# Optimization experiments

Measured on AMD Instinct MI355X. Metric: run time of the kernel, lower is better.

The kernel has to match this reference:

```python
import math
import jax
import jax.numpy as jnp
from jax import lax
import numpy as np

D_MODEL = 1024
BATCH = 2
SEQ = 8192
DEPTH = 2
DEC_BATCH = 16
DEC_SEQ = 4096

BRANCH_W = 512
N_BRANCH = 4
RWKV_HEADS = 8
RWKV_HD = 64
W_LORA = 64
A_LORA = 64
G_LORA = 128
DIFF_HEADS = 4
DIFF_HD = 64
DIFF_VD = 128
ROPE_DIM = DIFF_HD // 4
ROPE_THETA = 500000.0
Q_BLOCK = 128
FNET_GROUPS = 4
FNET_GD = BRANCH_W // FNET_GROUPS
POOL_GROUPS = 4
POOL_GD = BRANCH_W // POOL_GROUPS
POOL_WINDOWS = (2, 4, 8, 16)
D_FF = 2816
LN_EPS = 1e-5
LNX_EPS = 64e-5
RMS_EPS = 1e-5

RWKV_COLS = 3 * BRANCH_W + 2 * W_LORA + 2 * A_LORA + G_LORA
DIFF_COLS = 2 * DIFF_HEADS * 2 * DIFF_HD + DIFF_HEADS * DIFF_VD
FNET_COLS = BRANCH_W
POOL_COLS = BRANCH_W
GATE_COLS = N_BRANCH * D_MODEL
OFF_DIFF = RWKV_COLS
OFF_FNET = OFF_DIFF + DIFF_COLS
OFF_POOL = OFF_FNET + FNET_COLS
OFF_GATE = OFF_POOL + POOL_COLS
N_IN = OFF_GATE + GATE_COLS


def layer_norm(x, g=None, b=None, eps=LN_EPS):
    xf = x.astype(jnp.float32)
    mu = jnp.mean(xf, axis=-1, keepdims=True)
    var = jnp.mean(jnp.square(xf - mu), axis=-1, keepdims=True)
    y = (xf - mu) * lax.rsqrt(var + eps)
    if g is not None:
        y = y * g.astype(jnp.float32) + b.astype(jnp.float32)
    return y.astype(x.dtype)


def swiglu(h, w_in, w_out):
    u = h @ w_in
    a, b = jnp.split(u, 2, axis=-1)
    return (jax.nn.silu(a) * b) @ w_out


def centred_shift(t):
    tp = jnp.pad(t, ((0, 0), (1, 1), (0, 0)))
    return 0.5 * (tp[:, :-2] + tp[:, 2:])


def wkv7_scan(r, w, k, v, kk, a, reverse):
    B, S, H, N = r.shape
    tm = lambda t: jnp.swapaxes(t, 0, 1)

    def step(state, inp):
        r_t, w_t, k_t, v_t, kk_t, a_t = inp
        sa = jnp.einsum('bhvk,bhk->bhv', state, -kk_t)
        state = (state * w_t[:, :, None, :]
                 + sa[..., None] * (kk_t * a_t)[:, :, None, :]
                 + v_t[..., None] * k_t[:, :, None, :])
        y = jnp.einsum('bhvk,bhk->bhv', state, r_t)
        return state, y

    s0 = jnp.zeros((B, H, N, N), jnp.float32)
    _, ys = lax.scan(step, s0, (tm(r), tm(w), tm(k), tm(v), tm(kk), tm(a)), reverse=reverse)
    return tm(ys)


def rwkv7_mixer(p, mu, w0, w2, a0, a2, g2, k_k, k_a, r_k, lnx_g, lnx_b):
    dt = p.dtype
    B, S, _ = p.shape
    p = p.astype(jnp.float32)
    p = p + (centred_shift(p) - p) * mu
    sizes = (BRANCH_W, BRANCH_W, BRANCH_W, W_LORA, W_LORA, A_LORA, A_LORA)
    r, k, v, w1f, w1b, a1f, a1b, g1 = jnp.split(p, list(np.cumsum(sizes)), axis=-1)
    heads = lambda t: t.reshape(B, S, RWKV_HEADS, RWKV_HD)
    kk = heads(k * k_k)
    kk = kk / jnp.maximum(jnp.sqrt(jnp.sum(kk * kk, axis=-1, keepdims=True)), 1e-12)
    y = 0.0
    k_sum = 0.0
    for d, (w1, a1) in enumerate(((w1f, a1f), (w1b, a1b))):
        w_log = -jax.nn.softplus(-(w0[d] + jnp.tanh(w1) @ w2[d])) - 0.5
        decay = jnp.exp(-jnp.exp(w_log))
        a = jax.nn.sigmoid(a0[d] + a1 @ a2[d])
        k_d = k * (1.0 + (a - 1.0) * k_a)
        y = y + wkv7_scan(heads(r), heads(decay), heads(k_d), heads(v), kk, heads(a), reverse=(d == 1))
        k_sum = k_sum + k_d
    ym = jnp.mean(y, axis=-1, keepdims=True)
    yv = jnp.mean(jnp.square(y - ym), axis=-1, keepdims=True)
    y = ((y - ym) * lax.rsqrt(yv + LNX_EPS)).reshape(B, S, BRANCH_W) * lnx_g + lnx_b
    bonus = jnp.sum(heads(r * (0.5 * k_sum) * r_k), axis=-1, keepdims=True) * heads(v)
    y = y + bonus.reshape(B, S, BRANCH_W)
    g = jax.nn.sigmoid(g1) @ g2
    return (y * g).astype(dt)


def rope_tables(S):
    inv = ROPE_THETA ** (-jnp.arange(0, ROPE_DIM, 2, dtype=jnp.float32) / ROPE_DIM)
    ang = jnp.arange(S, dtype=jnp.float32)[:, None] * inv[None, :]
    return jnp.cos(ang), jnp.sin(ang)


def apply_partial_rope(x, cos, sin):
    half = ROPE_DIM // 2
    c = cos[None, :, None, None, :]
    s = sin[None, :, None, None, :]
    xr = x[..., :ROPE_DIM].astype(jnp.float32)
    x1, x2 = xr[..., :half], xr[..., half:]
    rot = jnp.concatenate([x1 * c - x2 * s, x1 * s + x2 * c], axis=-1).astype(x.dtype)
    return jnp.concatenate([rot, x[..., ROPE_DIM:]], axis=-1)


def diff_attention(p, lam, norm_g, lam_init):
    B, S, _ = p.shape
    H = DIFF_HEADS
    nq = H * 2 * DIFF_HD
    q = p[..., :nq].reshape(B, S, H, 2, DIFF_HD)
    k = p[..., nq:2 * nq].reshape(B, S, H, 2, DIFF_HD)
    v = p[..., 2 * nq:].reshape(B, S, H, DIFF_VD)
    cos, sin = rope_tables(S)
    q = apply_partial_rope(q, cos, sin)
    k = apply_partial_rope(k, cos, sin)
    q = q.transpose(0, 2, 3, 1, 4) * (DIFF_HD ** -0.5)
    k = k.transpose(0, 2, 3, 1, 4)
    v = v.transpose(0, 2, 1, 3)
    lf = lam.astype(jnp.float32)
    lam_full = jnp.exp(jnp.sum(lf[0] * lf[1])) - jnp.exp(jnp.sum(lf[2] * lf[3])) + lam_init
    nb = S // Q_BLOCK
    qb = q.reshape(B, H, 2, nb, Q_BLOCK, DIFF_HD).transpose(3, 0, 1, 2, 4, 5)

    def attend(qblk):
        s = jnp.einsum('bhjqd,bhjkd->bhjqk', qblk, k, preferred_element_type=jnp.float32)
        pr = jax.nn.softmax(s, axis=-1)
        a = pr[:, :, 0] - lam_full * pr[:, :, 1]
        return jnp.einsum('bhqk,bhkv->bhqv', a.astype(v.dtype), v)

    o = lax.map(attend, qb)
    o = o.transpose(1, 0, 3, 2, 4).reshape(B, S, H, DIFF_VD).astype(jnp.float32)
    o = o * lax.rsqrt(jnp.mean(o * o, axis=-1, keepdims=True) + RMS_EPS) * norm_g * (1.0 - lam_init)
    return o.reshape(B, S, H * DIFF_VD).astype(p.dtype)


def fourier_mixer(p):
    B, S, _ = p.shape
    xg = p.reshape(B, S, FNET_GROUPS, FNET_GD).astype(jnp.float32)
    f = jnp.fft.fftn(xg, axes=(1, 3), norm='ortho').real
    return f.reshape(B, S, FNET_COLS).astype(p.dtype)


def pool_mixer(p, scale):
    B, S, _ = p.shape
    xg = p.reshape(B, S, POOL_GROUPS, POOL_GD).astype(jnp.float32)
    cs = jnp.concatenate([jnp.zeros((B, 1, POOL_GROUPS, POOL_GD), jnp.float32), jnp.cumsum(xg, axis=1)], axis=1)
    half = jnp.array([w // 2 for w in POOL_WINDOWS], jnp.int32)[None, :]
    t = jnp.arange(S, dtype=jnp.int32)[:, None]
    lo = jnp.clip(t - half, 0, S)
    hi = jnp.clip(t + half, 0, S)
    gi = jnp.arange(POOL_GROUPS, dtype=jnp.int32)[None, :]
    win_sum = cs[:, hi, gi, :] - cs[:, lo, gi, :]
    count = (hi - lo).astype(jnp.float32)[None, :, :, None]
    pooled = win_sum / count - xg
    return (pooled.reshape(B, S, POOL_COLS) * scale).astype(p.dtype)


def encoder_layer(x, c, lam_init, ada_w, ada_b, ln_g, ln_b, ffa_w_in, ffa_w_out, ffb_w_in, ffb_w_out,
                  w_in, rwkv_mu, rwkv_w0, rwkv_w2, rwkv_a0, rwkv_a2, rwkv_g2, rwkv_kk, rwkv_ka, rwkv_rk,
                  rwkv_lnx_g, rwkv_lnx_b, diff_lam, diff_norm_g, pool_scale, w_branch, w_out):
    B, S, D = x.shape
    alpha = (2.0 * DEPTH) ** 0.25
    mod = (jax.nn.silu(c) @ ada_w + ada_b).reshape(B, 9, 1, D)

    def modulate(t, j):
        return layer_norm(t) * (1.0 + mod[:, 3 * j + 1]) + mod[:, 3 * j]

    def post(t, update, j):
        return layer_norm(alpha * t + (1.0 + mod[:, 3 * j + 2]) * update, ln_g[j], ln_b[j])

    x = post(x, 0.5 * swiglu(modulate(x, 0), ffa_w_in, ffa_w_out), 0)
    h = modulate(x, 1)
    p = h @ w_in
    y_rwkv = rwkv7_mixer(p[..., :OFF_DIFF], rwkv_mu, rwkv_w0, rwkv_w2, rwkv_a0, rwkv_a2, rwkv_g2,
                         rwkv_kk, rwkv_ka, rwkv_rk, rwkv_lnx_g, rwkv_lnx_b)
    y_diff = diff_attention(p[..., OFF_DIFF:OFF_FNET], diff_lam, diff_norm_g, lam_init)
    y_fnet = fourier_mixer(p[..., OFF_FNET:OFF_POOL])
    y_pool = pool_mixer(p[..., OFF_POOL:OFF_GATE], pool_scale)
    gates = jax.nn.sigmoid(p[..., OFF_GATE:].astype(jnp.float32)).astype(x.dtype).reshape(B, S, N_BRANCH, D)
    branches = jnp.stack([y_rwkv, y_diff, y_fnet, y_pool], axis=2)
    proj = jnp.einsum('bsnc,ncd->bsnd', branches, w_branch)
    merged = jnp.sum(gates * proj, axis=2)
    x = post(x, merged @ w_out, 1)
    x = post(x, 0.5 * swiglu(modulate(x, 2), ffb_w_in, ffb_w_out), 2)
    return x


def setup_inputs(seed: int = 0) -> dict:
    key = jax.random.key(seed)
    ks = jax.random.split(key, 32)
    f32 = jnp.float32
    nrm = lambda k, shape, s: jax.random.normal(k, shape, f32) * s
    beta = (8.0 * DEPTH) ** -0.25
    D = D_MODEL
    return {
        'x_prompt': nrm(ks[0], (BATCH, SEQ, D), 1.0),
        'x_sample': nrm(ks[1], (DEC_BATCH, DEC_SEQ, D), 1.0),
        'c_prompt': nrm(ks[2], (BATCH, D), 1.0),
        'c_sample': nrm(ks[3], (DEC_BATCH, D), 1.0),
        'ada_w': nrm(ks[4], (DEPTH, D, 9 * D), 0.1 * D ** -0.5),
        'ada_b': nrm(ks[5], (DEPTH, 9 * D), 0.01),
        'ln_g': 1.0 + nrm(ks[6], (DEPTH, 3, D), 0.05),
        'ln_b': nrm(ks[7], (DEPTH, 3, D), 0.02),
        'ffa_w_in': nrm(ks[8], (DEPTH, D, 2 * D_FF), D ** -0.5),
        'ffa_w_out': nrm(ks[9], (DEPTH, D_FF, D), beta * D_FF ** -0.5),
        'ffb_w_in': nrm(ks[10], (DEPTH, D, 2 * D_FF), D ** -0.5),
        'ffb_w_out': nrm(ks[11], (DEPTH, D_FF, D), beta * D_FF ** -0.5),
        'w_in': nrm(ks[12], (DEPTH, D, N_IN), D ** -0.5),
        'rwkv_mu': jax.random.uniform(ks[13], (DEPTH, RWKV_COLS), f32),
        'rwkv_w0': nrm(ks[14], (DEPTH, 2, BRANCH_W), 0.5),
        'rwkv_w2': nrm(ks[15], (DEPTH, 2, W_LORA, BRANCH_W), 0.5 * W_LORA ** -0.5),
        'rwkv_a0': nrm(ks[16], (DEPTH, 2, BRANCH_W), 0.3),
        'rwkv_a2': nrm(ks[17], (DEPTH, 2, A_LORA, BRANCH_W), 0.5 * A_LORA ** -0.5),
        'rwkv_g2': nrm(ks[18], (DEPTH, G_LORA, BRANCH_W), G_LORA ** -0.5),
        'rwkv_kk': 0.85 + nrm(ks[19], (DEPTH, BRANCH_W), 0.05),
        'rwkv_ka': 1.0 + nrm(ks[20], (DEPTH, BRANCH_W), 0.05),
        'rwkv_rk': nrm(ks[21], (DEPTH, BRANCH_W), 0.3),
        'rwkv_lnx_g': 1.0 + nrm(ks[22], (DEPTH, BRANCH_W), 0.05),
        'rwkv_lnx_b': nrm(ks[23], (DEPTH, BRANCH_W), 0.02),
        'diff_lam': nrm(ks[24], (DEPTH, 4, DIFF_HD), 0.1),
        'diff_norm_g': 1.0 + nrm(ks[25], (DEPTH, DIFF_VD), 0.05),
        'pool_scale': 1.0 + nrm(ks[26], (DEPTH, POOL_COLS), 0.1),
        'w_branch': nrm(ks[27], (DEPTH, N_BRANCH, BRANCH_W, D), BRANCH_W ** -0.5),
        'w_out': nrm(ks[28], (DEPTH, D, D), beta * D ** -0.5),
    }

# ... rest of the reference not shown
```

## Files before the change

kernel.hip:

```cpp
#include <hip/hip_runtime.h>
#include <hip/hip_cooperative_groups.h>
#include <cstdio>
#include <cstdint>
namespace cg = cooperative_groups;

typedef unsigned short bf16_t;
typedef _Float16 f16;
typedef short bf16x8 __attribute__((ext_vector_type(8)));
typedef float f32x4 __attribute__((ext_vector_type(4)));
typedef unsigned u32x4 __attribute__((ext_vector_type(4)));
typedef unsigned u32x2 __attribute__((ext_vector_type(2)));

#ifndef ONE_LAUNCH
#define ONE_LAUNCH 1
#endif
#ifndef PROBE_MASK
#define PROBE_MASK 0
#endif

constexpr int TP = 40960;
constexpr int NPASS = 2;
constexpr int NSEQ = 9;
constexpr int MT = TP / 128;
constexpr int N_IN_FULL = 8576;
constexpr float ALPHA = 1.41421356237f;

constexpr size_t OW_FA_IN = 0, OW_FA_OUT = 5767168, OW_FB_IN = 8650752, OW_FB_OUT = 14417920, OW_WIN = 17301504,
                 OW_WBR = 26083328, OW_WOUT = 28180480, OW_W2T = 29229056, OW_A2T = 29294592, OW_G2T = 29360128, WL_TOTAL = 29425664;
constexpr size_t WS_W = 0, WS_TW = 117702656, WS_MOD = 117735424, WS_HMOD = 119062528, WS_R = 202948608, WS_INVN = 1062780928, WS_CTR = 1064091648;
constexpr size_t R_RAW = 0, R_LIN = 157286400, R_WA = 188743680, R_G = 356515840, R_Q = 398458880, R_K = 440401920, R_VT = 482344960,
                 R_YFB = 524288000, R_ZC = 608174080, R_POOLP = 650117120, R_YB = 692060160, R_ACT = 0, R_MERGED = 0;
constexpr size_t SZ512 = (size_t)TP * 512;

struct Params { const float* in[29]; float* out; unsigned char* ws; };
struct Ctx { int tid, bid, nblk, wave_s; };
__device__ __forceinline__ int tid_now(int wave_s, int z) { return wave_s * 64 + (int)__builtin_amdgcn_mbcnt_hi(~0u, __builtin_amdgcn_mbcnt_lo(~0u, (unsigned)z)); }
typedef const float* const __attribute__((address_space(4)))* ptrtab_t;
struct PV { ptrtab_t tab; float* out; unsigned char* ws;
    __device__ __forceinline__ const float* inp(int i) const { return tab[i]; } };
constexpr int NT = 512, NWV = 8;
extern __shared__ __attribute__((aligned(16))) unsigned char dyn_smem[];
constexpr int LDS_BYTES = 131072;

__device__ __forceinline__ bf16_t f2bf(float f) { unsigned u = __float_as_uint(f); u += 0x7fffu + ((u >> 16) & 1u); return (bf16_t)(u >> 16); }
__device__ __forceinline__ float bf2f(bf16_t b) { return __uint_as_float(((unsigned)b) << 16); }
__device__ __forceinline__ unsigned pack2bf(float a, float b) { return (unsigned)f2bf(a) | ((unsigned)f2bf(b) << 16); }
__device__ __forceinline__ float wsum(float v) {
#pragma unroll
    for (int o = 32; o > 0; o >>= 1) v += __shfl_xor(v, o);
    return v;
}
__device__ __forceinline__ float sigmoidf_(float x) { return 1.0f / (1.0f + __expf(-x)); }
template <int CTRL> __device__ __forceinline__ float dppf(float v) { return __int_as_float(__builtin_amdgcn_update_dpp(0, __float_as_int(v), CTRL, 0xF, 0xF, true)); }
__device__ __forceinline__ float red8(float v) { v += dppf<0xB1>(v); v += dppf<0x4E>(v); v += dppf<0x141>(v); return v; }

__device__ __forceinline__ int grow_of(int pass, int lt) { return lt < 8192 ? pass * 8192 + lt : 16384 + pass * 32768 + (lt - 8192); }
__device__ __forceinline__ int brow_of(int pass, int lt) { return lt < 8192 ? pass : 2 + pass * 8 + ((lt - 8192) >> 12); }
__device__ __forceinline__ int pos_of(int lt) { return lt < 8192 ? lt : ((lt - 8192) & 4095); }
__device__ __forceinline__ int seqbase_of(int sq) { return sq == 0 ? 0 : 8192 + (sq - 1) * 4096; }
__device__ __forceinline__ int seqlen_of(int sq) { return sq == 0 ? 8192 : 4096; }

__device__ __forceinline__ bf16_t* wl(const PV& P, int layer) { return (bf16_t*)(P.ws + WS_W) + (size_t)layer * WL_TOTAL; }

template <int NJ, bool SWAP>
__device__ __forceinline__ void gemm_core(const Ctx& C, f32x4 (&acc)[4][NJ], const bf16_t* __restrict__ A, int lda, const bf16_t* __restrict__ B, int ldb, int K, unsigned char* smem) {
    const int tid = C.tid & 255, lane = tid & 63, wave = tid >> 6, wm = wave >> 1, wn = wave & 1, fr = lane & 15, fq = lane >> 4;
    smem += (C.tid >> 8) * 36864;
    u32x4 ra[4], rb[NJ];
#pragma unroll
    for (int i = 0; i < 4; ++i)
#pragma unroll
        for (int j = 0; j < NJ; ++j) acc[i][j] = (f32x4){0.f, 0.f, 0.f, 0.f};
    const int lrow = tid >> 3, lkc = (tid & 7) * 8;
#pragma unroll
    for (int i = 0; i < 4; ++i) ra[i] = *(const u32x4*)(A + (size_t)(lrow + 32 * i) * lda + lkc);
#pragma unroll
    for (int i = 0; i < NJ; ++i) rb[i] = *(const u32x4*)(B + (size_t)(lrow + 32 * i) * ldb + lkc);
    for (int k0 = 0; k0 < K; k0 += 64) {
        __syncthreads();
#pragma unroll
        for (int i = 0; i < 4; ++i) *(u32x4*)(smem + (lrow + 32 * i) * 144 + lkc * 2) = ra[i];
#pragma unroll
        for (int i = 0; i < NJ; ++i) *(u32x4*)(smem + 18432 + (lrow + 32 * i) * 144 + lkc * 2) = rb[i];
        __syncthreads();
        if (k0 + 64 < K) {
#pragma unroll
            for (int i = 0; i < 4; ++i) ra[i] = *(const u32x4*)(A + (size_t)(lrow + 32 * i) * lda + k0 + 64 + lkc);
#pragma unroll
            for (int i = 0; i < NJ; ++i) rb[i] = *(const u32x4*)(B + (size_t)(lrow + 32 * i) * ldb + k0 + 64 + lkc);
        }
#pragma unroll
        for (int ks = 0; ks < 2; ++ks) {
            bf16x8 af[4], bfr[NJ];
#pragma unroll
            for (int i = 0; i < 4; ++i) af[i] = *(const bf16x8*)(smem + (wm * 64 + i * 16 + fr) * 144 + (ks * 32 + fq * 8) * 2);
#pragma unroll
            for (int j = 0; j < NJ; ++j) bfr[j] = *(const bf16x8*)(smem + 18432 + (wn * NJ * 16 + j * 16 + fr) * 144 + (ks * 32 + fq * 8) * 2);
#pragma unroll
            for (int i = 0; i < 4; ++i)
#pragma unroll
                for (int j = 0; j < NJ; ++j)
                    acc[i][j] = SWAP ? __builtin_amdgcn_mfma_f32_16x16x32_bf16(bfr[j], af[i], acc[i][j], 0, 0, 0)
                                     : __builtin_amdgcn_mfma_f32_16x16x32_bf16(af[i], bfr[j], acc[i][j], 0, 0, 0);
        }
    }
}


namespace g256 {
constexpr int BK = 64, HALF = 128, HT = HALF * BK;
__device__ __forceinline__ int lds_byte(int r, int c) { int st = (r >> 4) * 2 + (c >> 5), rr = r & 15, cc = c & 31, ob = rr * 64 + cc * 2; return st * 1024 + (ob ^ (((ob >> 9) & 1) << 5)); }
__device__ __forceinline__ void stage_rc(unsigned b, unsigned& R, unsigned& Cc) { const unsigned st = b >> 10, sb = b & 1023u, swz = sb ^ (((sb >> 9) & 1u) << 5); R = (st >> 1) * 16u + (swz >> 6); Cc = (st & 1u) * 32u + ((swz & 63u) >> 1); }
}
__device__ __forceinline__ void gemm256(const Ctx& C, f32x4 (&acc)[2][2][4][2], const bf16_t* __restrict__ A, const bf16_t* __restrict__ Bt, const int K, const int brow, const int bcol) {
// ... 427 lines not shown
        const f32x4 m4 = *(const f32x4*)(mu + col);
        const float wm = pos > 0 ? 0.5f : 0.f, wp = pos < S - 1 ? 0.5f : 0.f;
        float o[4];
#pragma unroll
        for (int r = 0; r < 4; ++r) {
            const float p = (float)p0[r];
            float v = p + (wm * (float)pm[r] + wp * (float)pp[r] - p) * m4[r];
            if (c < 128) v = 1.0f - 2.0f / (__expf(2.0f * v) + 1.0f);
            else if (c >= 256) v = sigmoidf_(v);
            o[r] = v;
        }
        u32x2 w; w.x = pack2bf(o[0], o[1]); w.y = pack2bf(o[2], o[3]);
        *(u32x2*)(lin + (size_t)lt * 384 + c) = w;
    }
    for (int e = gid; e < TP * 128; e += gsz) {
        const int lt = e >> 7, c = (e & 127) * 4, g = c >> 7, half = 1 << g;
        const int pos = pos_of(lt), S = lt < 8192 ? 8192 : 4096;
        const int lo = max(pos - half, 0), hi = min(pos + half, S);
        const f16* base = poolp + (size_t)(lt - pos) * 512 + c;
        float s0 = 0.f, s1 = 0.f, s2 = 0.f, s3 = 0.f;
#pragma unroll
        for (int o = -8; o < 8; ++o) {
            const int tt = pos + o;
            const bool in = (o >= -half) && (o < half) && tt >= 0 && tt < S;
            if (in) { const f16x4_t v = *(const f16x4_t*)(base + (size_t)tt * 512); s0 += (float)v[0]; s1 += (float)v[1]; s2 += (float)v[2]; s3 += (float)v[3]; }
        }
        const f16x4_t x = *(const f16x4_t*)(base + (size_t)pos * 512);
        const f32x4 ps = *(const f32x4*)(pscale + c);
        const float ic = 1.0f / (float)(hi - lo);
        u32x2 w; w.x = pack2bf((s0 * ic - (float)x[0]) * ps[0], (s1 * ic - (float)x[1]) * ps[1]); w.y = pack2bf((s2 * ic - (float)x[2]) * ps[2], (s3 * ic - (float)x[3]) * ps[3]);
        *(u32x2*)(ypool + (size_t)lt * 512 + c) = w;
    }
    {
        float* invn = (float*)(P.ws + WS_INVN);
        const float* k_k = P.inp(19) + (size_t)layer * 512;
        const int lane = C.tid & 63, wave = C.tid >> 6;
        for (int lt = C.bid * NWV + wave; lt < TP; lt += C.nblk * NWV) {
            const int pos = pos_of(lt), S = lt < 8192 ? 8192 : 4096;
            float ss[8];
#pragma unroll
            for (int h = 0; h < 8; ++h) {
                const int c = h * 64 + lane;
                const float k = shiftv(raw, lt, pos, S, 512 + c, mu[512 + c]) * k_k[c];
                ss[h] = k * k;
            }
#pragma unroll
            for (int h = 0; h < 8; ++h) ss[h] = wsum(ss[h]);
            if (lane < 8) {
                float sel = ss[0];
#pragma unroll
                for (int h = 1; h < 8; ++h) sel = lane == h ? ss[h] : sel;
                invn[(size_t)lt * 8 + lane] = 1.0f / fmaxf(sqrtf(sel), 1e-12f);
            }
        }
    }
}

__device__ __forceinline__ void lora_phase(const Ctx& C, const PV& P, int layer, unsigned char* smem) {
    unsigned char* R = P.ws + WS_R;
    const bf16_t* lin = (const bf16_t*)(R + R_LIN); f16* wa = (f16*)(R + R_WA); f16* gbuf = (f16*)(R + R_G);
    const bf16_t* W = wl(P, layer);
    const int lane = C.tid & 63, wave = (C.tid >> 6) & 3, wm = wave >> 1, wn = wave & 1, fr = lane & 15, fq = lane >> 4;
    for (int t2 = C.bid; t2 < 5 * MT * 2; t2 += C.nblk) {
        const int t = t2 * 2 + (C.tid >> 8);
        const int which = t / (MT * 4), tt = t % (MT * 4), tm = tt >> 2, tn = tt & 3;
        const bf16_t* Bt; int K, acol; const float* bias = nullptr; f16* dst;
        if (which < 2) { Bt = W + OW_W2T + (size_t)which * 512 * 64; K = 64; acol = which * 64; bias = P.inp(14) + (size_t)(layer * 2 + which) * 512; dst = wa + (size_t)which * SZ512; }
        else if (which < 4) { const int d = which - 2; Bt = W + OW_A2T + (size_t)d * 512 * 64; K = 64; acol = 128 + d * 64; bias = P.inp(16) + (size_t)(layer * 2 + d) * 512; dst = wa + (size_t)which * SZ512; }
        else { Bt = W + OW_G2T; K = 128; acol = 256; dst = gbuf; }
        f32x4 acc[4][4];
        gemm_core<4, true>(C, acc, lin + (size_t)tm * 128 * 384 + acol, 384, Bt + (size_t)tn * 128 * K, K, K, smem);
#pragma unroll
        for (int i = 0; i < 4; ++i) {
            const int lt = tm * 128 + wm * 64 + i * 16 + fr;
#pragma unroll
            for (int jn = 0; jn < 4; ++jn) {
                const int n = tn * 128 + wn * 64 + jn * 16 + fq * 4;
                typedef f16 f16x4 __attribute__((ext_vector_type(4)));
                f16x4 h;
#pragma unroll
                for (int r = 0; r < 4; ++r) {
                    float v = acc[i][jn][r];
                    if (which < 2) {
                        const float z = bias[n + r] + v, nz = -z;
                        const float sp = fmaxf(nz, 0.f) + log1pf(expf(-fabsf(nz)));
                        v = expf(-expf(-sp - 0.5f));
                    } else if (which < 4) { v = 1.0f / (1.0f + expf(-(bias[n + r] + v))); }
                    h[r] = (f16)v;
                }
                *(f16x4*)(dst + (size_t)lt * 512 + n) = h;
            }
        }
    }
}

__device__ __forceinline__ void attn_items(const Ctx& C, const PV& P, int layer, int ctr_idx, unsigned char* smem) {
    unsigned char* R = P.ws + WS_R;
    const bf16_t* Qall = (const bf16_t*)(R + R_Q); const bf16_t* Kall = (const bf16_t*)(R + R_K); const bf16_t* Vall = (const bf16_t*)(R + R_VT);
    bf16_t* ydiff = (bf16_t*)(R + R_YB) + 1 * SZ512;
    const int tid = C.tid, lane = tid & 63, wave = tid >> 6, comp = wave & 1, rg = wave >> 1, fr = lane & 15, fq = lane >> 4;
    const float lam_init = layer == 0 ? 0.2f : (0.8f - 0.6f * 0.7408182206817179f);
    float lam_full;
    {
        const float* lm = P.inp(24) + (size_t)layer * 256;
        float s1 = 0.f, s2 = 0.f;
        for (int i = 0; i < 64; ++i) { s1 += lm[i] * lm[64 + i]; s2 += lm[128 + i] * lm[192 + i]; }
        lam_full = expf(s1) - expf(s2) + lam_init;
    }
    const float* normg = P.inp(25) + (size_t)layer * 128;
    unsigned* ctr = (unsigned*)(P.ws + WS_CTR) + ctr_idx;
    volatile unsigned* bc = (volatile unsigned*)(smem + 131056);
    for (;;) {
        __syncthreads();
        if (tid == 0) *bc = atomicAdd(ctr, 1u);
        __syncthreads();
        const int item = (int)*bc;
        if (item >= 1280) break;
        int sq, h, qb;
        if (item < 256) { sq = 0; h = item >> 6; qb = item & 63; } else { const int i2 = item - 256; sq = 1 + (i2 >> 7); h = (i2 >> 5) & 3; qb = i2 & 31; }
        const int lt0 = seqbase_of(sq), S = seqlen_of(sq);
        const bf16_t* Qb = Qall + (size_t)lt0 * 512; const bf16_t* Kb = Kall + (size_t)lt0 * 512; const bf16_t* Vb = Vall + (size_t)lt0 * 512 + (size_t)h * 128 * S;
        const int q0 = qb * 128 + rg * 32;
        bf16x8 bq[2][2];
#pragma unroll
        for (int qs = 0; qs < 2; ++qs)
#pragma unroll
            for (int ks = 0; ks < 2; ++ks) bq[qs][ks] = *(const bf16x8*)(Qb + ((size_t)(h * 2 + comp) * S + q0 + qs * 16 + fr) * 64 + ks * 32 + fq * 8);
        float m_run[2] = {-1e30f, -1e30f}, l_run[2] = {0.f, 0.f};
        f32x4 O[8][2];
#pragma unroll
        for (int a = 0; a < 8; ++a) { O[a][0] = (f32x4){0.f, 0.f, 0.f, 0.f}; O[a][1] = (f32x4){0.f, 0.f, 0.f, 0.f}; }
        u32x4 rk[2], rv[2];
        const int lrow = tid >> 3, lkc = (tid & 7) * 8;
#pragma unroll
        for (int i = 0; i < 2; ++i) {
            const int row = lrow + 64 * i, cm = row >> 6, key = row & 63;
            rk[i] = *(const u32x4*)(Kb + ((size_t)(h * 2 + cm) * S + key) * 64 + lkc);
            rv[i] = *(const u32x4*)(Vb + (size_t)row * S + lkc);
        }
        for (int kt0 = 0; kt0 < S; kt0 += 64) {
            __syncthreads();
#pragma unroll
            for (int i = 0; i < 2; ++i) {
                const int row = lrow + 64 * i;
                *(u32x4*)(smem + row * 144 + lkc * 2) = rk[i];
                *(u32x4*)(smem + 18432 + row * 144 + lkc * 2) = rv[i];
            }
            __syncthreads();
            if (kt0 + 64 < S) {
#pragma unroll
                for (int i = 0; i < 2; ++i) {
                    const int row = lrow + 64 * i, cm = row >> 6, key = row & 63;
                    rk[i] = *(const u32x4*)(Kb + ((size_t)(h * 2 + cm) * S + kt0 + 64 + key) * 64 + lkc);
                    rv[i] = *(const u32x4*)(Vb + (size_t)row * S + kt0 + 64 + lkc);
                }
            }
            f32x4 st[4][2];
#pragma unroll
            for (int t = 0; t < 4; ++t) {
                st[t][0] = (f32x4){0.f, 0.f, 0.f, 0.f}; st[t][1] = (f32x4){0.f, 0.f, 0.f, 0.f};
#pragma unroll
                for (int ks = 0; ks < 2; ++ks) {
                    const bf16x8 kf = *(const bf16x8*)(smem + (comp * 64 + t * 16 + fr) * 144 + (ks * 32 + fq * 8) * 2);
                    st[t][0] = __builtin_amdgcn_mfma_f32_16x16x32_bf16(kf, bq[0][ks], st[t][0], 0, 0, 0);
                    st[t][1] = __builtin_amdgcn_mfma_f32_16x16x32_bf16(kf, bq[1][ks], st[t][1], 0, 0, 0);
                }
            }
            bf16x8 pb[2][2];
#pragma unroll
            for (int qs = 0; qs < 2; ++qs) {
// ... 214 lines not shown
                f32x2 acc2 = s[0] * kk2[0];
#pragma unroll
                for (int j = 1; j < KT / 2; ++j) acc2 = __builtin_elementwise_fma(s[j], kk2[j], acc2);
                float sa = acc2[0] + acc2[1];
                sa += dppf<0xB1>(sa); sa += dppf<0x4E>(sa); sa += dppf<0x141>(sa);
                if (TPR == 16) sa += dppf<0x140>(sa);
                sa = -sa;
                const f32x2 sa2 = (f32x2){sa, sa}, vv2 = (f32x2){vv, vv};
                f32x2 y2 = (f32x2){0.f, 0.f};
#pragma unroll
                for (int j = 0; j < KT / 2; ++j) {
                    s[j] = __builtin_elementwise_fma(s[j], w2[j], __builtin_elementwise_fma(sa2, b2[j], vv2 * kd2[j]));
                    y2 = __builtin_elementwise_fma(s[j], r2[j], y2);
                }
                float y = y2[0] + y2[1];
                y += dppf<0xB1>(y); y += dppf<0x4E>(y);
                yv[i] = y;
            }
            if ((q & 3) == 0) {
#pragma unroll
                for (int i = 0; i < CH; ++i) ybuf[i * 128 + row * YP + (q >> 2)] = yv[i];
            }
        }
        if (cix + 1 < nch) stage((cix + 1) * CH, smem + ((cix + 1) & 1) * 32768);
        __syncthreads();
        {
            const float* ybuf = (const float*)(buf + 24576);
#pragma unroll
            for (int j = 0; j < NV; ++j) {
                const int i = (ROWS == 32) ? (tid >> 5) : ((tid >> 6) + 8 * j), rr = vr, tstep = cix * CH + i, t = d == 0 ? tstep : S - 1 - tstep;
                float y = 0.f;
#pragma unroll
                for (int p = 0; p < YP; ++p) y += ybuf[i * 128 + rr * YP + p];
                ydst[(size_t)(lt0 + t) * 512 + h * 64 + row0 + rr] = (f16)y;
            }
        }
    }
    __syncthreads();
}

__device__ __forceinline__ void finish_phase(const Ctx& C, const PV& P, int layer) {
    unsigned char* R = P.ws + WS_R;
    const f16* raw = (const f16*)(R + R_RAW); const f16* wa = (const f16*)(R + R_WA); const f16* gbuf = (const f16*)(R + R_G); const f16* yfb = (const f16*)(R + R_YFB);
    bf16_t* yr = (bf16_t*)(R + R_YB);
    const float* mu = P.inp(13) + (size_t)layer * 1920; const float* k_a = P.inp(20) + (size_t)layer * 512; const float* r_k = P.inp(21) + (size_t)layer * 512;
    const float* lg = P.inp(22) + (size_t)layer * 512; const float* lb = P.inp(23) + (size_t)layer * 512;
    const int lane = C.tid & 63, wave = C.tid >> 6, c = lane * 8;
    for (int lt = C.bid * NWV + wave; lt < TP; lt += C.nblk * NWV) {
        const int pos = pos_of(lt), S = lt < 8192 ? 8192 : 4096;
        const size_t rm = (size_t)(pos > 0 ? lt - 1 : lt) * 1920, r0 = (size_t)lt * 1920, rp = (size_t)(pos < S - 1 ? lt + 1 : lt) * 1920;
        const float wm = pos > 0 ? 0.5f : 0.f, wp = pos < S - 1 ? 0.5f : 0.f;
        const f16x8_t rA = *(const f16x8_t*)(raw + rm + c), rB = *(const f16x8_t*)(raw + r0 + c), rC = *(const f16x8_t*)(raw + rp + c);
        const f16x8_t kA = *(const f16x8_t*)(raw + rm + 512 + c), kB = *(const f16x8_t*)(raw + r0 + 512 + c), kC = *(const f16x8_t*)(raw + rp + 512 + c);
        const f16x8_t vA = *(const f16x8_t*)(raw + rm + 1024 + c), vB = *(const f16x8_t*)(raw + r0 + 1024 + c), vC = *(const f16x8_t*)(raw + rp + 1024 + c);
        const f16x8_t af = *(const f16x8_t*)(wa + 2 * SZ512 + (size_t)lt * 512 + c), ab = *(const f16x8_t*)(wa + 3 * SZ512 + (size_t)lt * 512 + c);
        const f16x8_t gg = *(const f16x8_t*)(gbuf + (size_t)lt * 512 + c);
        const f16x8_t yF = *(const f16x8_t*)(yfb + (size_t)lt * 512 + c), yB = *(const f16x8_t*)(yfb + SZ512 + (size_t)lt * 512 + c);
        float y[8], vv[8], bsum = 0.f, ysum = 0.f;
#pragma unroll
        for (int j = 0; j < 8; ++j) {
            const float r_ = (float)rB[j], k_ = (float)kB[j], v_ = (float)vB[j];
            const float r = r_ + (wm * (float)rA[j] + wp * (float)rC[j] - r_) * mu[c + j];
            const float k = k_ + (wm * (float)kA[j] + wp * (float)kC[j] - k_) * mu[512 + c + j];
            vv[j] = v_ + (wm * (float)vA[j] + wp * (float)vC[j] - v_) * mu[1024 + c + j];
            const float ka = k_a[c + j];
            const float ksum = k * (1.f + ((float)af[j] - 1.f) * ka) + k * (1.f + ((float)ab[j] - 1.f) * ka);
            bsum += r * (0.5f * ksum) * r_k[c + j];
            y[j] = (float)yF[j] + (float)yB[j]; ysum += y[j];
        }
        const float ym = red8(ysum) * (1.0f / 64.0f);
        float q = 0.f;
#pragma unroll
        for (int j = 0; j < 8; ++j) { const float dy = y[j] - ym; q += dy * dy; }
        const float rs = rsqrtf(red8(q) * (1.0f / 64.0f) + 64e-5f);
        const float bonus = red8(bsum);
        float o[8];
#pragma unroll
        for (int j = 0; j < 8; ++j) o[j] = ((y[j] - ym) * rs * lg[c + j] + lb[c + j] + bonus * vv[j]) * (float)gg[j];
        u32x4 w; w.x = pack2bf(o[0], o[1]); w.y = pack2bf(o[2], o[3]); w.z = pack2bf(o[4], o[5]); w.w = pack2bf(o[6], o[7]);
        *(u32x4*)(yr + (size_t)lt * 512 + c) = w;
    }
}

__device__ __forceinline__ void merge_phase(const Ctx& C, const PV& P, int layer, unsigned char* smem) {
    unsigned char* R = P.ws + WS_R;
    const bf16_t* hmod = (const bf16_t*)(P.ws + WS_HMOD); const bf16_t* yb = (const bf16_t*)(R + R_YB); bf16_t* merged = (bf16_t*)(R + R_MERGED);
    const bf16_t* W = wl(P, layer);
    const int lane = C.tid & 63, wave = (C.tid >> 6) & 3, wm = wave >> 1, wn = wave & 1, fr = lane & 15, fq = lane >> 4;
    for (int t2 = C.bid; t2 < MT * 8; t2 += C.nblk) {
        const int t = t2 * 2 + (C.tid >> 8);
        const int tm = t >> 4, tn = t & 15;
        f32x4 m[4][2];
#pragma unroll
        for (int i = 0; i < 4; ++i) { m[i][0] = (f32x4){0.f, 0.f, 0.f, 0.f}; m[i][1] = (f32x4){0.f, 0.f, 0.f, 0.f}; }
        for (int n = 0; n < 4; ++n) {
            f32x4 ag[4][2], ap[4][2];
            gemm_core<2, true>(C, ag, hmod + (size_t)tm * 128 * 1024, 1024, W + OW_WIN + (size_t)(4480 + n * 1024 + tn * 64) * 1024, 1024, 1024, smem);
#pragma unroll
            for (int i = 0; i < 4; ++i)
#pragma unroll
                for (int j = 0; j < 2; ++j)
#pragma unroll
                    for (int r = 0; r < 4; ++r) ag[i][j][r] = sigmoidf_(ag[i][j][r]);
            gemm_core<2, true>(C, ap, yb + (size_t)n * SZ512 + (size_t)tm * 128 * 512, 512, W + OW_WBR + (size_t)n * 1024 * 512 + (size_t)(tn * 64) * 512, 512, 512, smem);
#pragma unroll
            for (int i = 0; i < 4; ++i)
#pragma unroll
                for (int j = 0; j < 2; ++j) m[i][j] += ag[i][j] * ap[i][j];
        }
#pragma unroll
        for (int i = 0; i < 4; ++i) {
            const int lt = tm * 128 + wm * 64 + i * 16 + fr;
#pragma unroll
            for (int j = 0; j < 2; ++j) {
                const int n = tn * 64 + wn * 32 + j * 16 + fq * 4;
                uint2 w; w.x = pack2bf(m[i][j][0], m[i][j][1]); w.y = pack2bf(m[i][j][2], m[i][j][3]);
                *(uint2*)(merged + (size_t)lt * 1024 + n) = w;
            }
        }
    }
}

constexpr int PH_PER_LAYER = 14, PH_PER_PASS = 2 * PH_PER_LAYER + 1, NPHASE = 1 + NPASS * PH_PER_PASS;

__global__ void __launch_bounds__(512, 2) mk_forward(Params P0, int ph_lo, int ph_hi) {
    unsigned char* smem = dyn_smem;
    const int wave_s = __builtin_amdgcn_readfirstlane((int)threadIdx.x >> 6);
    for (int it_ = 2 * ph_lo; it_ < 2 * ph_hi; ++it_) {
        const int ph = it_ >> 1;
        if (it_ & 1) {
            if (PROBE_MASK == 0 || ph == 0) continue;
            const int r_ = (ph - 1) % PH_PER_PASS;
            if (r_ == PH_PER_PASS - 1 || !((PROBE_MASK >> (r_ % PH_PER_LAYER)) & 1)) continue;
        }
        if (it_ > 2 * ph_lo) cg::this_grid().sync();
        int z = 0; asm volatile("" : "+s"(z));
        Ctx C; C.tid = tid_now(wave_s, z); C.bid = (int)blockIdx.x + z; C.nblk = (int)gridDim.x + z; C.wave_s = wave_s;
        ptrtab_t tab = (ptrtab_t)__builtin_amdgcn_kernarg_segment_ptr();
        asm volatile("" : "+s"(tab));
        const PV P{tab, (float*)tab[29], (unsigned char*)tab[30]};
        if (ph == 0) { prep_phase(C, P, smem); continue; }
        const int q = ph - 1, pass = q / PH_PER_PASS, r = q % PH_PER_PASS;
        if (r == PH_PER_PASS - 1) { norm_phase(C, P, pass, P.inp(6) + (size_t)(1 * 3 + 2) * 1024, P.inp(7) + (size_t)(1 * 3 + 2) * 1024, 0, -1, false); continue; }
        const int layer = r / PH_PER_LAYER, lp = r % PH_PER_LAYER;
        const bf16_t* W = wl(P, layer);
        const float* lng = P.inp(6) + (size_t)layer * 3 * 1024; const float* lnb = P.inp(7) + (size_t)layer * 3 * 1024;
        unsigned char* R = P.ws + WS_R;
        switch (lp) {
            case 0:
                if (layer == 0) norm_phase(C, P, pass, nullptr, nullptr, 0, 0, true);
                else norm_phase(C, P, pass, P.inp(6) + (size_t)((layer - 1) * 3 + 2) * 1024, P.inp(7) + (size_t)((layer - 1) * 3 + 2) * 1024, layer, 0, false);
                break;
            case 1: ffn_up_phase(C, P, W + OW_FA_IN); break;
            case 2: resid_gemm_phase(C, P, pass, (const bf16_t*)(R + R_ACT), 2816, W + OW_FA_OUT, layer, 0, 0.5f); break;
            case 3: norm_phase(C, P, pass, lng, lnb, layer, 1, false); break;
            case 4: win_phase(C, P, layer); break;
            case 5: lin_pool_phase(C, P, layer); break;
            case 6: lora_phase(C, P, layer, smem); break;
            case 7:
                if (C.bid < 32) scan_block<4>(C, P, layer, 0, C.bid >> 2, (C.bid >> 1) & 1, (C.bid & 1) * 32, smem);
                else if (C.bid < 160) { const int i2 = C.bid - 32; scan_block<8>(C, P, layer, 1 + (i2 >> 4), (i2 >> 1) & 7, i2 & 1, 0, smem); }
                attn_items(C, P, layer, pass * 2 + layer, smem); fft_items(C, P, smem); break;
            case 8: finish_phase(C, P, layer); break;
            case 9: merge_phase(C, P, layer, smem); break;
            case 10: resid_gemm_phase(C, P, pass, (const bf16_t*)(R + R_MERGED), 1024, W + OW_WOUT, layer, 1, 1.0f); break;
            case 11: norm_phase(C, P, pass, lng + 1024, lnb + 1024, layer, 2, false); break;
            case 12: ffn_up_phase(C, P, W + OW_FB_IN); break;
            default: resid_gemm_phase(C, P, pass, (const bf16_t*)(R + R_ACT), 2816, W + OW_FB_OUT, layer, 2, 0.5f); break;
        }
    }
}

extern "C" void kernel_launch(void* const* d_in, const int* in_sizes, int n_in, void* d_out, int out_size, void* d_ws, size_t ws_size, hipStream_t stream) {
    static int grid_blocks = 0;
    if (!grid_blocks) {
        int dev = 0, cus = 0, per_cu = 0;
        (void)hipGetDevice(&dev);
        (void)hipDeviceGetAttribute(&cus, hipDeviceAttributeMultiprocessorCount, dev);
        (void)hipFuncSetAttribute((const void*)mk_forward, hipFuncAttributeMaxDynamicSharedMemorySize, LDS_BYTES);
        (void)hipOccupancyMaxActiveBlocksPerMultiprocessor(&per_cu, mk_forward, NT, LDS_BYTES);
        if (per_cu < 1) per_cu = 1;
        if (per_cu > 1) per_cu = 1;
        grid_blocks = cus * per_cu;
    }
    Params p{};
    for (int i = 0; i < 29; ++i) p.in[i] = (const float*)d_in[i];
    p.out = (float*)d_out; p.ws = (unsigned char*)d_ws;
#if ONE_LAUNCH
    int lo = 0, hi = NPHASE;
    void* args[] = {&p, &lo, &hi};
    hipError_t e = hipLaunchCooperativeKernel((void*)mk_forward, dim3(grid_blocks), dim3(NT), args, LDS_BYTES, stream);
    if (e != hipSuccess) fprintf(stderr, "cooperative launch failed: %s (grid %d)\n", hipGetErrorString(e), grid_blocks);
#else
    for (int ph = 0; ph < NPHASE; ++ph) {
        int lo = ph, hi = ph + 1;
        void* args[] = {&p, &lo, &hi};
        (void)hipLaunchCooperativeKernel((void*)mk_forward, dim3(grid_blocks), dim3(NT), args, LDS_BYTES, stream);
    }
#endif
}
```

Measured before the change: 26.52 ms.

## Split merge into gate GEMM and branch GEMM phases with 256-tiles

The fused merge phase, which ran small 128x64 gate and branch GEMMs per tile, is replaced by two grid-wide phases. A gates phase runs one large 256x256-tile GEMM producing all sigmoid gates into a bf16 buffer. A branch phase runs 256-tiled GEMMs per branch and accumulates gate*branch products into an fp32 scratch before writing merged bf16. The LoRA decay activation is also simplified to exp(-e^{-0.5}*sigmoid(z)) using fast intrinsics. Bigger tiles improve reuse, at the cost of an extra grid sync and heavy extra global traffic for the gates buffer and the fp32 accumulator.

Result: faster. 24.72 ms (-6.8%).

```diff
diff --git a/kernel.hip b/kernel.hip
--- a/kernel.hip
+++ b/kernel.hip
@@ -29,7 +29,8 @@
                  OW_WBR = 26083328, OW_WOUT = 28180480, OW_W2T = 29229056, OW_A2T = 29294592, OW_G2T = 29360128, WL_TOTAL = 29425664;
 constexpr size_t WS_W = 0, WS_TW = 117702656, WS_MOD = 117735424, WS_HMOD = 119062528, WS_R = 202948608, WS_INVN = 1062780928, WS_CTR = 1064091648;
 constexpr size_t R_RAW = 0, R_LIN = 157286400, R_WA = 188743680, R_G = 356515840, R_Q = 398458880, R_K = 440401920, R_VT = 482344960,
-                 R_YFB = 524288000, R_ZC = 608174080, R_POOLP = 650117120, R_YB = 692060160, R_ACT = 0, R_MERGED = 0;
+                 R_YFB = 524288000, R_ZC = 608174080, R_POOLP = 650117120, R_YB = 692060160, R_ACT = 0,
+                 R_GATES = 0  , R_M32 = 398458880  , R_MERGED = 566231040  ;
 constexpr size_t SZ512 = (size_t)TP * 512;
 
 struct Params { const float* in[29]; float* out; unsigned char* ws; };
@@ -623,10 +624,9 @@
                 for (int r = 0; r < 4; ++r) {
                     float v = acc[i][jn][r];
                     if (which < 2) {
-                        const float z = bias[n + r] + v, nz = -z;
-                        const float sp = fmaxf(nz, 0.f) + log1pf(expf(-fabsf(nz)));
-                        v = expf(-expf(-sp - 0.5f));
-                    } else if (which < 4) { v = 1.0f / (1.0f + expf(-(bias[n + r] + v))); }
+                        const float z = bias[n + r] + v;
+                        v = __expf(-0.6065306597126334f * sigmoidf_(z));
+                    } else if (which < 4) { v = sigmoidf_(bias[n + r] + v); }
                     h[r] = (f16)v;
                 }
                 *(f16x4*)(dst + (size_t)lt * 512 + n) = h;
@@ -1007,46 +1007,70 @@
     }
 }
 
-__device__ __forceinline__ void merge_phase(const Ctx& C, const PV& P, int layer, unsigned char* smem) {
+__device__ __forceinline__ void gates_phase(const Ctx& C, const PV& P, int layer) {
+    const bf16_t* hmod = (const bf16_t*)(P.ws + WS_HMOD);
+    const bf16_t* Wt = wl(P, layer) + OW_WIN + (size_t)4480 * 1024;
+    bf16_t* gates = (bf16_t*)(P.ws + WS_R + R_GATES);
+    int pm, pn;
+    for (int it = 0; tile_order(it, C.nblk, C.bid, TP / 256, 16, pm, pn); ++it) {
+        f32x4 acc[2][2][4][2];
+        gemm256(C, acc, hmod, Wt, 1024, pm * 256, pn * 256);
+        int z2 = 0; asm volatile("" : "+s"(z2));
+        const int tid2 = tid_now(C.wave_s, z2), lane = tid2 & 63, wid = tid2 >> 6, wr = wid >> 2, wc = wid & 3, fr = lane & 15, fq = lane >> 4;
+#pragma unroll
+        for (int ai = 0; ai < 2; ++ai)
+#pragma unroll
+            for (int m = 0; m < 4; ++m) {
+                const int lt = pm * 256 + ai * 128 + wr * 64 + m * 16 + fr;
+#pragma unroll
+                for (int bj = 0; bj < 2; ++bj)
+#pragma unroll
+                    for (int n = 0; n < 2; ++n) {
+                        const int col = pn * 256 + bj * 128 + wc * 32 + n * 16 + fq * 4;
+                        const f32x4 v = acc[ai][bj][m][n];
+                        u32x2 w; w.x = pack2bf(sigmoidf_(v[0]), sigmoidf_(v[1])); w.y = pack2bf(sigmoidf_(v[2]), sigmoidf_(v[3]));
+                        *(u32x2*)(gates + (size_t)lt * 4096 + col) = w;
+                    }
+            }
+    }
+}
+__device__ __forceinline__ void branch_phase(const Ctx& C, const PV& P, int layer) {
     unsigned char* R = P.ws + WS_R;
-    const bf16_t* hmod = (const bf16_t*)(P.ws + WS_HMOD); const bf16_t* yb = (const bf16_t*)(R + R_YB); bf16_t* merged = (bf16_t*)(R + R_MERGED);
-    const bf16_t* W = wl(P, layer);
-    const int lane = C.tid & 63, wave = (C.tid >> 6) & 3, wm = wave >> 1, wn = wave & 1, fr = lane & 15, fq = lane >> 4;
-    for (int t2 = C.bid; t2 < MT * 8; t2 += C.nblk) {
-        const int t = t2 * 2 + (C.tid >> 8);
-        const int tm = t >> 4, tn = t & 15;
-        f32x4 m[4][2];
-#pragma unroll
-        for (int i = 0; i < 4; ++i) { m[i][0] = (f32x4){0.f, 0.f, 0.f, 0.f}; m[i][1] = (f32x4){0.f, 0.f, 0.f, 0.f}; }
-        for (int n = 0; n < 4; ++n) {
-            f32x4 ag[4][2], ap[4][2];
-            gemm_core<2, true>(C, ag, hmod + (size_t)tm * 128 * 1024, 1024, W + OW_WIN + (size_t)(4480 + n * 1024 + tn * 64) * 1024, 1024, 1024, smem);
-#pragma unroll
-            for (int i = 0; i < 4; ++i)
-#pragma unroll
-                for (int j = 0; j < 2; ++j)
-#pragma unroll
-                    for (int r = 0; r < 4; ++r) ag[i][j][r] = sigmoidf_(ag[i][j][r]);
-            gemm_core<2, true>(C, ap, yb + (size_t)n * SZ512 + (size_t)tm * 128 * 512, 512, W + OW_WBR + (size_t)n * 1024 * 512 + (size_t)(tn * 64) * 512, 512, 512, smem);
-#pragma unroll
-            for (int i = 0; i < 4; ++i)
-#pragma unroll
-                for (int j = 0; j < 2; ++j) m[i][j] += ag[i][j] * ap[i][j];
-        }
-#pragma unroll
-        for (int i = 0; i < 4; ++i) {
-            const int lt = tm * 128 + wm * 64 + i * 16 + fr;
-#pragma unroll
-            for (int j = 0; j < 2; ++j) {
-                const int n = tn * 64 + wn * 32 + j * 16 + fq * 4;
-                uint2 w; w.x = pack2bf(m[i][j][0], m[i][j][1]); w.y = pack2bf(m[i][j][2], m[i][j][3]);
-                *(uint2*)(merged + (size_t)lt * 1024 + n) = w;
-            }
-        }
-    }
-}
-
-constexpr int PH_PER_LAYER = 14, PH_PER_PASS = 2 * PH_PER_LAYER + 1, NPHASE = 1 + NPASS * PH_PER_PASS;
+    const bf16_t* yb = (const bf16_t*)(R + R_YB); const bf16_t* gates = (const bf16_t*)(R + R_GATES);
+    float* m32 = (float*)(R + R_M32); bf16_t* merged = (bf16_t*)(R + R_MERGED);
+    const bf16_t* W = wl(P, layer) + OW_WBR;
+    int pm, pn;
+    for (int it = 0; tile_order(it, C.nblk, C.bid, TP / 256, 4, pm, pn); ++it) {
+        for (int nb = 0; nb < 4; ++nb) {
+            f32x4 acc[2][2][4][2];
+            gemm256(C, acc, yb + (size_t)nb * SZ512, W + (size_t)nb * 1024 * 512, 512, pm * 256, pn * 256);
+            int z2 = 0; asm volatile("" : "+s"(z2));
+            const int tid2 = tid_now(C.wave_s, z2), lane = tid2 & 63, wid = tid2 >> 6, wr = wid >> 2, wc = wid & 3, fr = lane & 15, fq = lane >> 4;
+#pragma unroll
+            for (int ai = 0; ai < 2; ++ai)
+#pragma unroll
+                for (int m = 0; m < 4; ++m) {
+                    const int lt = pm * 256 + ai * 128 + wr * 64 + m * 16 + fr;
+#pragma unroll
+                    for (int bj = 0; bj < 2; ++bj)
+#pragma unroll
+                        for (int n = 0; n < 2; ++n) {
+                            const int col = pn * 256 + bj * 128 + wc * 32 + n * 16 + fq * 4;
+                            const u32x2 gw = *(const u32x2*)(gates + (size_t)lt * 4096 + nb * 1024 + col);
+                            f32x4 g; g[0] = __uint_as_float(gw.x << 16); g[1] = __uint_as_float(gw.x & 0xffff0000u); g[2] = __uint_as_float(gw.y << 16); g[3] = __uint_as_float(gw.y & 0xffff0000u);
+                            f32x4 mv = g * acc[ai][bj][m][n];
+                            f32x4* mp = (f32x4*)(m32 + (size_t)lt * 1024 + col);
+                            if (nb > 0) mv += *mp;
+                            if (nb < 3) *mp = mv;
+                            else { u32x2 w; w.x = pack2bf(mv[0], mv[1]); w.y = pack2bf(mv[2], mv[3]); *(u32x2*)(merged + (size_t)lt * 1024 + col) = w; }
+                        }
+                    asm volatile("" ::: "memory");
+                }
+        }
+    }
+}
+
+constexpr int PH_PER_LAYER = 15, PH_PER_PASS = 2 * PH_PER_LAYER + 1, NPHASE = 1 + NPASS * PH_PER_PASS;
 
 __global__ void __launch_bounds__(512, 2) mk_forward(Params P0, int ph_lo, int ph_hi) {
     unsigned char* smem = dyn_smem;
@@ -1087,10 +1111,11 @@
                 else if (C.bid < 160) { const int i2 = C.bid - 32; scan_block<8>(C, P, layer, 1 + (i2 >> 4), (i2 >> 1) & 7, i2 & 1, 0, smem); }
                 attn_items(C, P, layer, pass * 2 + layer, smem); fft_items(C, P, smem); break;
             case 8: finish_phase(C, P, layer); break;
-            case 9: merge_phase(C, P, layer, smem); break;
-            case 10: resid_gemm_phase(C, P, pass, (const bf16_t*)(R + R_MERGED), 1024, W + OW_WOUT, layer, 1, 1.0f); break;
-            case 11: norm_phase(C, P, pass, lng + 1024, lnb + 1024, layer, 2, false); break;
-            case 12: ffn_up_phase(C, P, W + OW_FB_IN); break;
+            case 9: gates_phase(C, P, layer); break;
+            case 10: branch_phase(C, P, layer); break;
+            case 11: resid_gemm_phase(C, P, pass, (const bf16_t*)(R + R_MERGED), 1024, W + OW_WOUT, layer, 1, 1.0f); break;
+            case 12: norm_phase(C, P, pass, lng + 1024, lnb + 1024, layer, 2, false); break;
+            case 13: ffn_up_phase(C, P, W + OW_FB_IN); break;
             default: resid_gemm_phase(C, P, pass, (const bf16_t*)(R + R_ACT), 2816, W + OW_FB_OUT, layer, 2, 0.5f); break;
         }
     }
```
